# Kernel tuning notes

Measured on AMD Instinct MI355X. Metric: run time of the kernel, lower is better.

Reference implementation:

```python
"""Hybrid bidirectional encoder trunk (DEPTH layers + final RMSNorm) applied with the same weights to two request groups.

Inputs:
  x_prompt (BATCH, SEQ, D_MODEL), x_sample (DEC_BATCH, DEC_SEQ, D_MODEL)
  rel_bias (N_BUCKETS, H_DIFF) shared T5 relative-position bias table, final_norm_g (D_MODEL,)
  per-layer weights stacked with a leading DEPTH axis.
Outputs: (y_prompt (BATCH, SEQ, D_MODEL), y_sample (DEC_BATCH, DEC_SEQ, D_MODEL)).

Layer: x += W_out( sig(g_a) * W_a(DiffAttn(h)) + sig(g_b) * W_b(MLA(h)) ), h = RMSNorm(x)
       x += W_down( silu(conv3(W_up RMSNorm(x))_gate) * conv3(W_up RMSNorm(x))_up )
All q/k/v, latent, rotary-key and gate columns come from one combined input projection.
"""
import math
import jax, jax.numpy as jnp
from jax import lax

D_MODEL = 4096
BATCH = 4
SEQ = 4096
DEPTH = 1
DEC_BATCH = 2
DEC_SEQ = 8192

H_DIFF = D_MODEL // 256
DH_DIFF = 64
V_DIFF = 2 * DH_DIFF
H_MLA = D_MODEL // 256
Q_LORA = 1024
KV_LORA = 512
QK_NOPE = 128
QK_ROPE = 64
V_MLA = 128
ROPE_THETA = 10000.0
N_BUCKETS = 32
MAX_DISTANCE = 128
D_FF = 11008
CONV_WIDTH = 3
Q_BLOCK = 128
EPS = 1e-6

DIFF_Q_COLS = H_DIFF * 2 * DH_DIFF
DIFF_K_COLS = H_DIFF * 2 * DH_DIFF
DIFF_V_COLS = H_DIFF * V_DIFF
MLA_V_COLS = H_MLA * V_MLA
GATE_COLS = 2 * D_MODEL
IN_COLS = DIFF_Q_COLS + DIFF_K_COLS + DIFF_V_COLS + Q_LORA + KV_LORA + QK_ROPE + GATE_COLS
IN_SPLITS = (
    DIFF_Q_COLS,
    DIFF_Q_COLS + DIFF_K_COLS,
    DIFF_Q_COLS + DIFF_K_COLS + DIFF_V_COLS,
    DIFF_Q_COLS + DIFF_K_COLS + DIFF_V_COLS + Q_LORA,
    DIFF_Q_COLS + DIFF_K_COLS + DIFF_V_COLS + Q_LORA + KV_LORA,
    DIFF_Q_COLS + DIFF_K_COLS + DIFF_V_COLS + Q_LORA + KV_LORA + QK_ROPE,
)


def rmsnorm(x, g):
    xf = x.astype(jnp.float32)
    y = xf * lax.rsqrt(jnp.mean(xf * xf, axis=-1, keepdims=True) + EPS) * g.astype(jnp.float32)
    return y.astype(x.dtype)


def t5_bucket(rel):
    nb = N_BUCKETS // 2
    max_exact = nb // 2
    ret = (rel > 0).astype(jnp.int32) * nb
    n = jnp.abs(rel)
    nf = jnp.maximum(n, max_exact).astype(jnp.float32)
    large = max_exact + (jnp.log(nf / max_exact) / math.log(MAX_DISTANCE / max_exact)
                         * (nb - max_exact)).astype(jnp.int32)
    large = jnp.minimum(large, nb - 1)
    return ret + jnp.where(n < max_exact, n, large)


def to_blocks(t):
    b, s = t.shape[0], t.shape[1]
    return t.reshape((b, s // Q_BLOCK, Q_BLOCK) + t.shape[2:]).swapaxes(0, 1)


def from_blocks(t):
    n, b, q = t.shape[0], t.shape[1], t.shape[2]
    return t.swapaxes(0, 1).reshape((b, n * q) + t.shape[3:])


def rope(x, cos, sin):
    xf = x.astype(jnp.float32)
    x1, x2 = jnp.split(xf, 2, axis=-1)
    return jnp.concatenate([x1 * cos - x2 * sin, x1 * sin + x2 * cos], axis=-1).astype(x.dtype)


def diff_attention(q, k, v, lam, rel_bias):
    s_len = k.shape[1]
    scale = DH_DIFF ** -0.5
    kpos = jnp.arange(s_len, dtype=jnp.int32)
    qb = to_blocks(q)
    nblk = qb.shape[0]

    def one(args):
        qi, bi = args
        qpos = bi * Q_BLOCK + jnp.arange(Q_BLOCK, dtype=jnp.int32)
        bias = rel_bias[t5_bucket(kpos[None, :] - qpos[:, None])]
        bias = bias.astype(jnp.float32).transpose(2, 0, 1)
        s = jnp.einsum('bqhcd,bkhcd->bhcqk', qi, k).astype(jnp.float32) * scale
        p = jax.nn.softmax(s + bias[None, :, None], axis=-1)
        a = p[:, :, 0] - lam * p[:, :, 1]
        return jnp.einsum('bhqk,bkhe->bqhe', a.astype(v.dtype), v)

    out = lax.map(one, (qb, jnp.arange(nblk, dtype=jnp.int32)))
    return from_blocks(out)


def mla_attention(q_nope, q_pe, k_nope, k_pe, v):
    scale = (QK_NOPE + QK_ROPE) ** -0.5

    def one(args):
        qn, qp = args
        s = (jnp.einsum('bqhd,bkhd->bhqk', qn, k_nope)
             + jnp.einsum('bqhr,bkr->bhqk', qp, k_pe)).astype(jnp.float32) * scale
        p = jax.nn.softmax(s, axis=-1)
        return jnp.einsum('bhqk,bkhe->bqhe', p.astype(v.dtype), v)

    out = lax.map(one, (to_blocks(q_nope), to_blocks(q_pe)))
    return from_blocks(out)


def depthwise_conv3(h, w, b):
    hp = jnp.pad(h, ((0, 0), (1, 1), (0, 0)))
    return hp[:, :-2] * w[0] + hp[:, 1:-1] * w[1] + hp[:, 2:] * w[2] + b


def encoder_layer(x, layer_idx, rel_bias, rms_attn_g, w_in, lambda_q1, lambda_k1, lambda_q2,
                  lambda_k2, diff_subln_g, mla_q_norm_g, w_mla_q_up, mla_kv_norm_g, w_mla_kv_up,
                  w_branch_a, w_branch_b, w_out, rms_ffn_g, w_ffn_up, conv_w, conv_b, w_ffn_down):
    b, s_len, _ = x.shape
    h = rmsnorm(x, rms_attn_g)
    proj = h @ w_in
    dq, dk, dv, q_lat, kv_lat, k_pe, gates = jnp.split(proj, IN_SPLITS, axis=-1)

    lambda_init = 0.8 - 0.6 * math.exp(-0.3 * layer_idx)
    f32 = jnp.float32
    lam = (jnp.exp(jnp.sum(lambda_q1.astype(f32) * lambda_k1.astype(f32)))
           - jnp.exp(jnp.sum(lambda_q2.astype(f32) * lambda_k2.astype(f32))) + lambda_init)
    a_out = diff_attention(dq.reshape(b, s_len, H_DIFF, 2, DH_DIFF),
                           dk.reshape(b, s_len, H_DIFF, 2, DH_DIFF),
                           dv.reshape(b, s_len, H_DIFF, V_DIFF), lam, rel_bias)
    a_out = rmsnorm(a_out, diff_subln_g) * (1.0 - lambda_init)
    a_out = a_out.astype(x.dtype).reshape(b, s_len, DIFF_V_COLS)

    q = (rmsnorm(q_lat, mla_q_norm_g) @ w_mla_q_up).reshape(b, s_len, H_MLA, QK_NOPE + QK_ROPE)
    q_nope, q_pe = q[..., :QK_NOPE], q[..., QK_NOPE:]
    kv = (rmsnorm(kv_lat, mla_kv_norm_g) @ w_mla_kv_up).reshape(b, s_len, H_MLA, QK_NOPE + V_MLA)
    k_nope, v_mla = kv[..., :QK_NOPE], kv[..., QK_NOPE:]
    pos = jnp.arange(s_len, dtype=jnp.float32)
    inv_freq = ROPE_THETA ** (-jnp.arange(0, QK_ROPE, 2, dtype=jnp.float32) / QK_ROPE)
    ang = pos[:, None] * inv_freq[None, :]
    cos, sin = jnp.cos(ang), jnp.sin(ang)
    q_pe = rope(q_pe, cos[None, :, None, :], sin[None, :, None, :])
    k_pe = rope(k_pe, cos[None], sin[None])
    b_out = mla_attention(q_nope, q_pe, k_nope, k_pe, v_mla).reshape(b, s_len, MLA_V_COLS)

    g_a, g_b = jnp.split(gates, 2, axis=-1)
    merged = jax.nn.sigmoid(g_a) * (a_out @ w_branch_a) + jax.nn.sigmoid(g_b) * (b_out @ w_branch_b)
    x = x + merged @ w_out

    h2 = rmsnorm(x, rms_ffn_g)
    u = depthwise_conv3(h2 @ w_ffn_up, conv_w, conv_b)
    gate, up = jnp.split(u, 2, axis=-1)
    x = x + (jax.nn.silu(gate) * up) @ w_ffn_down
    return x


def setup_inputs(seed: int = 0) -> dict:
    key = jax.random.key(seed)
    ks = jax.random.split(key, 24)
    f32 = jnp.float32
    L = DEPTH

    def nrm(k, shape, fan_in):
        return jax.random.normal(k, shape, f32) * (fan_in ** -0.5)

    def gain(k, shape):
        return 1.0 + 0.02 * jax.random.normal(k, shape, f32)

    return {
        'x_prompt': jax.random.normal(ks[0], (BATCH, SEQ, D_MODEL), f32),
        'x_sample': jax.random.normal(ks[1], (DEC_BATCH, DEC_SEQ, D_MODEL), f32),
        'rel_bias': 0.5 * jax.random.normal(ks[2], (N_BUCKETS, H_DIFF), f32),
        'final_norm_g': gain(ks[3], (D_MODEL,)),
        'rms_attn_g': gain(ks[4], (L, D_MODEL)),
        'w_in': nrm(ks[5], (L, D_MODEL, IN_COLS), D_MODEL),
        'lambda_q1': 0.1 * jax.random.normal(ks[6], (L, DH_DIFF), f32),
        'lambda_k1': 0.1 * jax.random.normal(ks[7], (L, DH_DIFF), f32),
        'lambda_q2': 0.1 * jax.random.normal(ks[8], (L, DH_DIFF), f32),
        'lambda_k2': 0.1 * jax.random.normal(ks[9], (L, DH_DIFF), f32),
        'diff_subln_g': gain(ks[10], (L, V_DIFF)),
        'mla_q_norm_g': gain(ks[11], (L, Q_LORA)),
        'w_mla_q_up': nrm(ks[12], (L, Q_LORA, H_MLA * (QK_NOPE + QK_ROPE)), Q_LORA),
        'mla_kv_norm_g': gain(ks[13], (L, KV_LORA)),
        'w_mla_kv_up': nrm(ks[14], (L, KV_LORA, H_MLA * (QK_NOPE + V_MLA)), KV_LORA),
        'w_branch_a': nrm(ks[15], (L, DIFF_V_COLS, D_MODEL), DIFF_V_COLS),
        'w_branch_b': nrm(ks[16], (L, MLA_V_COLS, D_MODEL), MLA_V_COLS),
        'w_out': nrm(ks[17], (L, D_MODEL, D_MODEL), D_MODEL),
        'rms_ffn_g': gain(ks[18], (L, D_MODEL)),
        'w_ffn_up': nrm(ks[19], (L, D_MODEL, 2 * D_FF), D_MODEL),
        'conv_w': nrm(ks[20], (L, CONV_WIDTH, 2 * D_FF), CONV_WIDTH),
        'conv_b': 0.02 * jax.random.normal(ks[21], (L, 2 * D_FF), f32),
        'w_ffn_down': nrm(ks[22], (L, D_FF, D_MODEL), D_FF),
    }


def reference(x_prompt, x_sample, rel_bias, final_norm_g, rms_attn_g, w_in, lambda_q1, lambda_k1,
              lambda_q2, lambda_k2, diff_subln_g, mla_q_norm_g, w_mla_q_up, mla_kv_norm_g,
              w_mla_kv_up, w_branch_a, w_branch_b, w_out, rms_ffn_g, w_ffn_up, conv_w, conv_b,
              w_ffn_down):
    def trunk(x):
        for l in range(DEPTH):
            x = encoder_layer(x, l, rel_bias, rms_attn_g[l], w_in[l], lambda_q1[l], lambda_k1[l],
                              lambda_q2[l], lambda_k2[l], diff_subln_g[l], mla_q_norm_g[l],
                              w_mla_q_up[l], mla_kv_norm_g[l], w_mla_kv_up[l], w_branch_a[l],
                              w_branch_b[l], w_out[l], rms_ffn_g[l], w_ffn_up[l], conv_w[l],
                              conv_b[l], w_ffn_down[l])
        return rmsnorm(x, final_norm_g)

    y_prompt = trunk(x_prompt)
    y_sample = trunk(x_sample)
    return (y_prompt, y_sample)
```

## Files before the change

kernel.hip:

```cpp
#include <hip/hip_runtime.h>
#include <cstdio>
#include <cstdint>
#include <cmath>

#ifndef I8_IN
#define I8_IN 1
#endif
#ifndef ATT_CINIT
#define ATT_CINIT 1
#endif
constexpr float CS_DIFF = 0.125f * 1.4426950408889634f;
#ifndef CONV_FUSE
#define CONV_FUSE 1
#endif
#ifndef I8_MID
#define I8_MID 1
#endif
#ifndef I8_UP
#define I8_UP 1
#endif
#ifndef FP8_DOWN
#define FP8_DOWN 1
#endif
constexpr float S_WD = 1024.f, S_ACT8 = 8.f;
// ... 38 lines not shown

__device__ __forceinline__ int lane_id_fresh() { unsigned ones = ~0u; asm volatile("" : "+s"(ones)); return (int)__builtin_amdgcn_mbcnt_hi(ones, __builtin_amdgcn_mbcnt_lo(ones, 0u)); }

constexpr int DM = 4096, NTOK = 32768, TG = 8192, NGRP = 4;
constexpr int NIN = 16128;
constexpr int C_DQ = 0, C_DK = 2048, C_DV = 4096, C_QLAT = 6144, C_KVLAT = 7168, C_GATE = 7680, C_KPE = 15872;
constexpr int DFF = 11008, NUP = 22016, NQ = 3072, NKV = 4096;
constexpr float EPS = 1e-6f;

constexpr size_t MiB = 1u << 20;
constexpr size_t WS_CTL = 0, CTL_ZERO_BYTES = 1 * MiB;
constexpr size_t WS_COS = 1 * MiB, WS_SIN = 2 * MiB, WS_BIAS = 3 * MiB, WS_LAM = 3 * MiB + 32768;
constexpr size_t WS_CSIN = 3 * MiB + 65536, WS_CSUP = 3 * MiB + 131072, WS_RSH = 3 * MiB + 262144;
constexpr size_t WS_CSQ = 3 * MiB + 320 * 1024, WS_CSKV = 3 * MiB + 336 * 1024, WS_CSA = 3 * MiB + 352 * 1024, WS_CSB = 3 * MiB + 368 * 1024, WS_CSO = 3 * MiB + 384 * 1024;
constexpr size_t WS_RSQL = 3 * MiB + 400 * 1024, WS_RSKVL = 3 * MiB + 432 * 1024, WS_RSA = 3 * MiB + 464 * 1024, WS_RSB = 3 * MiB + 496 * 1024, WS_RSM = 3 * MiB + 528 * 1024;
constexpr size_t WS_WIN = 4 * MiB, WS_WQ = 130 * MiB, WS_WKV = 136 * MiB, WS_WA = 140 * MiB, WS_WB = 156 * MiB, WS_WO = 172 * MiB, WS_WUP = 204 * MiB, WS_WD = 376 * MiB;
constexpr size_t WS_ACT = 462 * MiB;
constexpr size_t WS_H = WS_ACT, WS_P = WS_ACT + 64 * MiB, WS_Q = WS_ACT + 316 * MiB, WS_KV = WS_ACT + 364 * MiB, WS_AO = WS_ACT + 428 * MiB, WS_BO = WS_ACT + 460 * MiB, WS_MG = WS_ACT + 492 * MiB, WS_STASH = WS_ACT + 556 * MiB;
constexpr size_t WS_Y = WS_ACT + 64 * MiB, WS_ACTV = WS_ACT + 408 * MiB;
constexpr size_t WS_QL8 = WS_ACT + 588 * MiB, WS_KVL8 = WS_ACT + 596 * MiB, WS_AO8 = WS_ACT + 600 * MiB, WS_BO8 = WS_ACT + 616 * MiB, WS_MG8 = WS_ACT + 632 * MiB;
constexpr size_t WS_X1 = WS_ACT + 664 * MiB;
constexpr size_t WS_END = WS_ACT + 728 * MiB;
static_assert(WS_WIN + (size_t)NIN * DM * 2 <= WS_WQ && WS_WUP + (size_t)NUP * DM * 2 <= WS_WD && WS_WD + (size_t)DM * DFF * 2 <= WS_ACT, "weight map");
static_assert(WS_P + (size_t)TG * NIN * 2 <= WS_Q && WS_Y + (size_t)TG * NUP * 2 <= WS_ACTV && WS_ACTV + (size_t)TG * DFF * 2 <= WS_STASH + 32 * MiB, "activation map");

namespace pg8 {
constexpr int BM = 256, BK = 64, HALF = 128, HTB = HALF * BK * 2, STAGE_BYTES = 8 * HTB, NXCD = 8, WGM = 8;
__host__ __device__ __forceinline__ int lds_byte(int r, int c) { const int st = (r >> 4) * 2 + (c >> 5), rr = r & 15, cc = c & 31, ob = rr * 64 + cc * 2; return st * 1024 + (ob ^ (((ob >> 9) & 1) << 5)); }
__host__ __device__ __forceinline__ void stage_rc(int b, int& R, int& C) { const int st = b / 1024, sb = b % 1024, swz = sb ^ (((sb >> 9) & 1) << 5); R = (st >> 1) * 16 + swz / 64; C = (st & 1) * 32 + (swz % 64) / 2; }
__host__ __device__ __forceinline__ int perm32(int rho) { const int n = rho >> 4, i = rho & 15; return 8 * (i >> 2) + 4 * n + (i & 3); }

struct Unit { int pm, pn; };
struct Gemm { const bf16* A; int lda; const bf16* Bt; int M, N, K; };

struct StaticOrder {
    int nM, nN, nwg, G, c;
    __device__ void init(int M, int N, int G_, int c_) { nM = M / BM; nN = N / BM; nwg = nM * nN; G = G_; c = c_; }
    __device__ bool next(int i, Unit& u) const {
        const long L = (long)i * G + c; if (L >= nwg) return false;
// ... 234 lines not shown
#pragma unroll
                for (int mm = 0; mm < 2; ++mm) { const int m = 2 * mh + mm; const size_t off = (size_t)(row0 + ai * HALF + m * 16) * ld + col0;
#pragma unroll
                    for (int bj = 0; bj < 2; ++bj) { const f32x4 o0 = sv[mm][bj][0] + tof(acc[ai][bj][m][0]) * (cv[bj][0] * rsv[mm]), o1 = sv[mm][bj][1] + tof(acc[ai][bj][m][1]) * (cv[bj][1] * rsv[mm]);
                        u32x4 w; w.x = cvt_pk_bf16(o0[0], o0[1]); w.y = cvt_pk_bf16(o0[2], o0[3]); w.z = cvt_pk_bf16(o1[0], o1[1]); w.w = cvt_pk_bf16(o1[2], o1[3]); *(u32x4*)(dst + off + bj * HALF) = w; } }
                asm volatile("" ::: "memory");
            }
    }
};

__device__ __forceinline__ float dpp_from_prev_lane(float v) { return __builtin_bit_cast(float, __builtin_amdgcn_update_dpp(0, __builtin_bit_cast(int, v), 0x121, 0xF, 0xF, false)); }
__device__ __forceinline__ float dpp_from_next_lane(float v) { return __builtin_bit_cast(float, __builtin_amdgcn_update_dpp(0, __builtin_bit_cast(int, v), 0x12F, 0xF, 0xF, false)); }
struct EpiConv {
    unsigned char* act; bf16* yb; const float* cw; const float* cb; const unsigned char* wsb; float oscale;
    template <class AccT> __device__ __forceinline__ void operator()(const AccT (&acc)[2][2][4][2], const Unit& u, int wr, int wc, int fr, int fq) const {
        const float* rs = (const float*)(wsb + WS_RSH); const float* cs = (const float*)(wsb + WS_CSUP);
#pragma unroll
        for (int n = 0; n < 2; ++n) {
            const int ch0 = wc * 32 + 8 * fq + 4 * n, cg = u.pn * 128 + ch0, colg = u.pn * BM + ch0;
            const f32x4 csg = *(const f32x4*)(cs + colg), csu = *(const f32x4*)(cs + colg + HALF), bg = *(const f32x4*)(cb + cg), bu = *(const f32x4*)(cb + DFF + cg);
            f32x4 wg[3], wu[3];
#pragma unroll
            for (int t = 0; t < 3; ++t) { wg[t] = *(const f32x4*)(cw + t * NUP + cg); wu[t] = *(const f32x4*)(cw + t * NUP + DFF + cg); }
#pragma unroll
            for (int ai = 0; ai < 2; ++ai) {
                const int rowb = u.pm * BM + ai * HALF + wr * 64;
                f32x4 yg[4], yu[4];
#pragma unroll
                for (int m = 0; m < 4; ++m) { const float rsv = rs[rowb + 16 * m + fr]; yg[m] = tof(acc[ai][0][m][n]) * (csg * rsv); yu[m] = tof(acc[ai][1][m][n]) * (csu * rsv); }
                if (fr < 2 || fr >= 14) { const bool lo = fr < 2; bf16* yr = yb + ((size_t)(rowb >> 6) * 4 + (lo ? fr : fr - 12)) * NUP + colg;
                    const f32x4 a0 = lo ? yg[0] : yg[3], b0 = lo ? yu[0] : yu[3];
// ... 392 lines not shown
#define P_WDT ((bf16*)(ws + WS_WD))
#define P_COS ((float*)(ws + WS_COS))
#define P_SIN ((float*)(ws + WS_SIN))
#define P_BIAS2 ((float*)(ws + WS_BIAS))
#define P_LAM ((float*)(ws + WS_LAM))
#define P_CSIN ((float*)(ws + WS_CSIN))
#define P_CSUP ((float*)(ws + WS_CSUP))
#define P_RSH ((float*)(ws + WS_RSH))
#define P_QL8 ((unsigned char*)(ws + WS_QL8))
#define P_KVL8 ((unsigned char*)(ws + WS_KVL8))
#define P_AO8 ((unsigned char*)(ws + WS_AO8))
#define P_BO8 ((unsigned char*)(ws + WS_BO8))
#define P_MG8 ((unsigned char*)(ws + WS_MG8))
#define P_X1 ((bf16*)(ws + WS_X1))
#define P_H ((bf16*)(ws + WS_H))
#define P_P ((bf16*)(ws + WS_P))
#define P_Q ((bf16*)(ws + WS_Q))
#define P_KV ((bf16*)(ws + WS_KV))
#define P_AO ((bf16*)(ws + WS_AO))
#define P_BO ((bf16*)(ws + WS_BO))
#define P_MG ((bf16*)(ws + WS_MG))
#define P_STASH ((float*)(ws + WS_STASH))
#define P_Y ((bf16*)(ws + WS_Y))
#define P_ACT ((bf16*)(ws + WS_ACTV))
#define XG() ((g < 2) ? A->in[I_XP] + (size_t)g * TG * DM : A->in[I_XS] + (size_t)(g - 2) * TG * DM)
#define OG() (A->out + (size_t)g * TG * DM)
constexpr int NSTEP_PER_GROUP = I8_MID ? 14 : 12, NSTEPS = NGRP * NSTEP_PER_GROUP;

__global__ void __launch_bounds__(NWAVES * 64, 2) enc_fwd(Args args) {
    extern __shared__ __attribute__((aligned(16))) unsigned char lds[];
    LAS unsigned char* ldsL = (LAS unsigned char*)lds;
    volatile LAS unsigned* MISC = (volatile LAS unsigned*)(ldsL + MISC_OFF);
    const int wave = __builtin_amdgcn_readfirstlane((int)threadIdx.x >> 6);
    const int G = gridDim.x; const int bx = blockIdx.x; const int vcu0 = (G % 8 == 0) ? (bx % 8) * (G / 8) + bx / 8 : bx;
    unsigned char* ws = args.ws;
    unsigned* ctl = (unsigned*)(ws + WS_CTL);
    { const int tid0 = wave * 64 + lane_id_fresh(); for (int u = tid0; u < (LDS_BYTES - RING_BYTES) / 4; u += NWAVES * 64) ((LAS unsigned*)(ldsL + RING_BYTES))[u] = 0u; }
    __syncthreads();
    XcdBarrier bar; bar.bar = ctl + CW_BAR; bar.x = 0; bar.st = nullptr;
#if !MK_PER_STEP_LAUNCH
    bar = xcd_barrier_post(ctl + CW_BAR, MISC + 8, (wave * 64 + lane_id_fresh()) == 0);
#endif
// ... 228 lines not shown
#pragma unroll
                for (int j = 0; j < 8; ++j) { a[j] = *(const u32x4*)(srow + 512 * j);
                    mx = __builtin_fmaxf(mx, __builtin_fmaxf(__builtin_fmaxf(__builtin_fmaxf(__builtin_fabsf(bf_lo(a[j].x)), __builtin_fabsf(bf_hi(a[j].x))), __builtin_fmaxf(__builtin_fabsf(bf_lo(a[j].y)), __builtin_fabsf(bf_hi(a[j].y)))),
                                                      __builtin_fmaxf(__builtin_fmaxf(__builtin_fabsf(bf_lo(a[j].z)), __builtin_fabsf(bf_hi(a[j].z))), __builtin_fmaxf(__builtin_fabsf(bf_lo(a[j].w)), __builtin_fabsf(bf_hi(a[j].w)))))); }
                mx = wave_max(mx); const float inv = mx > 0.f ? 127.f / mx : 0.f; if (lane == 0) ((float*)(ws + WS_RSM))[m] = mx * (1.f / 127.f);
                unsigned char* drow = P_MG8 + (size_t)m * DM + lane * 8;
#pragma unroll
                for (int j = 0; j < 8; ++j) { u32x2 q; q.x = pack4_i8(bf_lo(a[j].x) * inv, bf_hi(a[j].x) * inv, bf_lo(a[j].y) * inv, bf_hi(a[j].y) * inv); q.y = pack4_i8(bf_lo(a[j].z) * inv, bf_hi(a[j].z) * inv, bf_lo(a[j].w) * inv, bf_hi(a[j].w) * inv); *(u32x2*)(drow + 512 * j) = q; }
            }
        }
        SEAM();
#endif

        if (RUN() && EN(7)) { LOCAL_TID();
            pg8::Gemm gm{I8_MID ? (const bf16*)P_MG8 : P_MG, I8_MID ? DM / 2 : DM, P_WOT, TG, DM, I8_MID ? DM / 2 : DM}; pg8::StaticOrder S; S.init(TG, DM, G, bx);
            pg8::EpiResT<I8_MID != 0, false> E{XG(), P_X1, DM, 1.f, ws}; REP_LOOP_GEMM { int l2_ = lane_id_fresh(); asm volatile("" : "+v"(l2_)); pg8::gemm_phase<pg8::EpiResT<I8_MID != 0, false>, I8_MID ? 2 : 0>(ldsL, gm, S, E, wave * 64 + l2_); }
        }
        SEAM();

        if (RUN() && EN(8)) { LOCAL_TID();
            const float* gv = A->in[I_RFG];
            for (int m = gw; m < TG; m += NGW) {
                const u32x2* xr = (const u32x2*)(P_X1 + (size_t)m * DM) + lane; f32x4 v[16]; float s = 0.f;
#pragma unroll
                for (int j = 0; j < 16; ++j) { const u32x2 w = xr[64 * j]; v[j] = (f32x4){bf_lo(w.x), bf_hi(w.x), bf_lo(w.y), bf_hi(w.y)}; s += (v[j].x * v[j].x + v[j].y * v[j].y) + (v[j].z * v[j].z + v[j].w * v[j].w); }
                const float rstd = 1.0f / sqrtf(wave_sum(s) * (1.f / DM) + EPS);
                if (I8_UP) { float mx = 0.f;
#pragma unroll
                    for (int j = 0; j < 16; ++j) { const f32x4 gg = ((const f32x4*)gv)[64 * j + lane]; v[j] = v[j] * rstd * gg; mx = __builtin_fmaxf(__builtin_fmaxf(mx, __builtin_fmaxf(__builtin_fabsf(v[j].x), __builtin_fabsf(v[j].y))), __builtin_fmaxf(__builtin_fabsf(v[j].z), __builtin_fabsf(v[j].w))); }
                    mx = wave_max(mx); const float inv = mx > 0.f ? 127.f / mx : 0.f; if (lane == 0) P_RSH[m] = mx * (1.f / 127.f);
                    unsigned* o4 = (unsigned*)((unsigned char*)P_H + (size_t)m * DM) + lane;
#pragma unroll
                    for (int j = 0; j < 16; ++j) o4[64 * j] = pack4_i8(v[j].x * inv, v[j].y * inv, v[j].z * inv, v[j].w * inv);
                } else {
                u32x2* o8 = (u32x2*)(P_H + (size_t)m * DM) + lane;
#pragma unroll
                for (int j = 0; j < 16; ++j) { const f32x4 gg = ((const f32x4*)gv)[64 * j + lane]; u32x2 w; w.x = cvt_pk_bf16(v[j].x * rstd * gg.x, v[j].y * rstd * gg.y); w.y = cvt_pk_bf16(v[j].z * rstd * gg.z, v[j].w * rstd * gg.w); o8[64 * j] = w; }
                }
            }
        }
        SEAM();

        if (RUN() && EN(9)) { LOCAL_TID();
            pg8::Gemm gm{P_H, I8_UP ? DM / 2 : DM, P_WUPT, TG, NUP, I8_UP ? DM / 2 : DM}; pg8::StaticOrder S; S.init(TG, NUP, G, bx);
#if CONV_FUSE
            static_assert(I8_UP, "CONV_FUSE needs the int8 up GEMM");
            pg8::EpiConv E{(unsigned char*)P_ACT, P_Y, A->in[I_CW], A->in[I_CB], ws, FP8_DOWN ? S_ACT8 : 1.f}; REP_LOOP_GEMM { int l2_ = lane_id_fresh(); asm volatile("" : "+v"(l2_)); pg8::gemm_phase<pg8::EpiConv, 2>(ldsL, gm, S, E, wave * 64 + l2_); }
#else
            pg8::EpiStoreT<I8_UP != 0, WS_RSH, WS_CSUP> E{P_Y, NUP, 0, 0, 1.f, ws}; REP_LOOP_GEMM { int l2_ = lane_id_fresh(); asm volatile("" : "+v"(l2_)); pg8::gemm_phase<pg8::EpiStoreT<I8_UP != 0, WS_RSH, WS_CSUP>, I8_UP ? 2 : 0>(ldsL, gm, S, E, wave * 64 + l2_); }
#endif
        }
        SEAM();

#if CONV_FUSE
        if (RUN() && EN(10)) { LOCAL_TID();
            const float* cw = A->in[I_CW]; const float* cb = A->in[I_CB];
            constexpr int NCB = DFF / 256, NITEM = NCB * (TG / 64) * 2;
            for (int it = gw; it < NITEM; it += NGW) {
                const int cbk = it % NCB, be = it / NCB, b = be >> 1, edge = be & 1, c0 = cbk * 256 + lane * 4, t = b * 64 + (edge ? 63 : 0);
                const int colg = (c0 >> 7) * 256 + (c0 & 127);
                const f32x4 wg0 = *(const f32x4*)(cw + c0), wg1 = *(const f32x4*)(cw + NUP + c0), wg2 = *(const f32x4*)(cw + 2 * NUP + c0), bg = *(const f32x4*)(cb + c0);
                const f32x4 wu0 = *(const f32x4*)(cw + DFF + c0), wu1 = *(const f32x4*)(cw + NUP + DFF + c0), wu2 = *(const f32x4*)(cw + 2 * NUP + DFF + c0), bu = *(const f32x4*)(cb + DFF + c0);
                auto ldyb = [&](int blk, int slot, f32x4& yg, f32x4& yu) {
                    const bf16* p = P_Y + ((size_t)blk * 4 + slot) * NUP + colg; const u32x2 a = *(const u32x2*)p, bb = *(const u32x2*)(p + 128);
                    yg = (f32x4){bf_lo(a.x), bf_hi(a.x), bf_lo(a.y), bf_hi(a.y)}; yu = (f32x4){bf_lo(bb.x), bf_hi(bb.x), bf_lo(bb.y), bf_hi(bb.y)}; };
                const f32x4 z = (f32x4){0.f, 0.f, 0.f, 0.f};
                f32x4 pg = z, pu = z, cg, cu, ng = z, nu = z;
                if (edge == 0) { ldyb(b, 0, cg, cu); ldyb(b, 1, ng, nu); if ((t & posmask) != 0) ldyb(b - 1, 3, pg, pu); }
                else { ldyb(b, 3, cg, cu); ldyb(b, 2, pg, pu); if (((t + 1) & posmask) != 0) ldyb(b + 1, 0, ng, nu); }
                const f32x4 ug = wg0 * pg + wg1 * cg + wg2 * ng + bg, uu = wu0 * pu + wu1 * cu + wu2 * nu + bu;
                float a[4];
#pragma unroll
                for (int j = 0; j < 4; ++j) a[j] = ug[j] * fast_sigmoid(ug[j]) * uu[j];
                if (FP8_DOWN) *(unsigned*)((unsigned char*)P_ACT + (size_t)t * DFF + c0) = pack4_fp8(a[0] * S_ACT8, a[1] * S_ACT8, a[2] * S_ACT8, a[3] * S_ACT8);
                else { u32x2 w; w.x = cvt_pk_bf16(a[0], a[1]); w.y = cvt_pk_bf16(a[2], a[3]); *(u32x2*)(P_ACT + (size_t)t * DFF + c0) = w; }
            }
        }
#else
        if (RUN() && EN(10)) { LOCAL_TID();
            const float* cw = A->in[I_CW]; const float* cb = A->in[I_CB];
            constexpr int RCH = 64, NCB = DFF / 256, NITEM = NCB * (TG / RCH);
            for (int it = gw; it < NITEM; it += NGW) {
                const int cbk = it % NCB, rc = it / NCB, c0 = cbk * 256 + lane * 4, t0 = rc * RCH;
                f32x4 wg0 = *(const f32x4*)(cw + c0), wg1 = *(const f32x4*)(cw + NUP + c0), wg2 = *(const f32x4*)(cw + 2 * NUP + c0), bg = *(const f32x4*)(cb + c0);
                f32x4 wu0 = *(const f32x4*)(cw + DFF + c0), wu1 = *(const f32x4*)(cw + NUP + DFF + c0), wu2 = *(const f32x4*)(cw + 2 * NUP + DFF + c0), bu = *(const f32x4*)(cb + DFF + c0);
                auto ldrow = [&](int t, f32x4& yg, f32x4& yu) {
                    const u32x2 a = *(const u32x2*)(P_Y + (size_t)t * NUP + c0), b = *(const u32x2*)(P_Y + (size_t)t * NUP + DFF + c0);
                    yg = (f32x4){bf_lo(a.x), bf_hi(a.x), bf_lo(a.y), bf_hi(a.y)}; yu = (f32x4){bf_lo(b.x), bf_hi(b.x), bf_lo(b.y), bf_hi(b.y)}; };
                const f32x4 z = (f32x4){0.f, 0.f, 0.f, 0.f};
                f32x4 pg = z, pu = z, cg, cu, ng, nu;
                if ((t0 & posmask) != 0) ldrow(t0 - 1, pg, pu);
                ldrow(t0, cg, cu);
#pragma unroll 4
                for (int t = t0; t < t0 + RCH; ++t) {
                    if (((t + 1) & posmask) != 0) ldrow(t + 1, ng, nu); else { ng = z; nu = z; }
                    const f32x4 ug = wg0 * pg + wg1 * cg + wg2 * ng + bg, uu = wu0 * pu + wu1 * cu + wu2 * nu + bu;
                    float a[4];
#pragma unroll
                    for (int j = 0; j < 4; ++j) a[j] = ug[j] * fast_sigmoid(ug[j]) * uu[j];
                    if (FP8_DOWN) *(unsigned*)((unsigned char*)P_ACT + (size_t)t * DFF + c0) = pack4_fp8(a[0] * S_ACT8, a[1] * S_ACT8, a[2] * S_ACT8, a[3] * S_ACT8);
                    else { u32x2 w; w.x = cvt_pk_bf16(a[0], a[1]); w.y = cvt_pk_bf16(a[2], a[3]); *(u32x2*)(P_ACT + (size_t)t * DFF + c0) = w; }
                    pg = cg; pu = cu; cg = ng; cu = nu;
                }
            }
        }
#endif
        SEAM();

        if (RUN() && EN(11)) { LOCAL_TID();
            pg8::Gemm gm{P_ACT, FP8_DOWN ? DFF / 2 : DFF, P_WDT, TG, DM, FP8_DOWN ? DFF / 2 : DFF}; pg8::StaticOrder S; S.init(TG, DM, G, bx);
            pg8::EpiResT<false, true> E{P_X1, P_X1, DM, FP8_DOWN ? 1.f / (S_WD * S_ACT8) : 1.f, ws}; { int l2_ = lane_id_fresh(); asm volatile("" : "+v"(l2_)); pg8::gemm_phase<pg8::EpiResT<false, true>, FP8_DOWN ? 1 : 0>(ldsL, gm, S, E, wave * 64 + l2_); }
        }
        SEAM();

        if (RUN() && EN(12)) { LOCAL_TID();
            const float* gv = A->in[I_FNG];
            for (int m = gw; m < TG; m += NGW) {
                const u32x2* xr = (const u32x2*)(P_X1 + (size_t)m * DM) + lane; f32x4* orow = (f32x4*)(OG() + (size_t)m * DM) + lane; f32x4 v[16]; float s = 0.f;
#pragma unroll
                for (int j = 0; j < 16; ++j) { const u32x2 w = xr[64 * j]; v[j] = (f32x4){bf_lo(w.x), bf_hi(w.x), bf_lo(w.y), bf_hi(w.y)}; s += (v[j].x * v[j].x + v[j].y * v[j].y) + (v[j].z * v[j].z + v[j].w * v[j].w); }
                const float rstd = 1.0f / sqrtf(wave_sum(s) * (1.f / DM) + EPS);
#pragma unroll
                for (int j = 0; j < 16; ++j) { const f32x4 gg = ((const f32x4*)gv)[64 * j + lane]; orow[64 * j] = v[j] * rstd * gg; }
            }
        }
        SEAM();
    }
#undef RUN
#undef SEAM
}

extern "C" void kernel_launch(void* const* d_in, const int* in_sizes, int n_in, void* d_out, int out_size, void* d_ws, size_t ws_size, hipStream_t stream) {
    static int grid = 0;
    if (grid == 0) {
        if (n_in != 23 || out_size != NTOK * DM || ws_size < WS_END) { fprintf(stderr, "kernel_launch: unexpected shapes: n_in %d out %d ws %zu (need %zu)\n", n_in, out_size, ws_size, (size_t)WS_END); grid = -1; return; }
        int dev = 0, cus = 0, per_cu = 0;
        if (hipGetDevice(&dev) != hipSuccess || hipDeviceGetAttribute(&cus, hipDeviceAttributeMultiprocessorCount, dev) != hipSuccess) { grid = -1; return; }
        if (hipFuncSetAttribute((const void*)enc_fwd, hipFuncAttributeMaxDynamicSharedMemorySize, LDS_BYTES) != hipSuccess) { fprintf(stderr, "kernel_launch: hipFuncSetAttribute failed\n"); grid = -1; return; }
        if (hipOccupancyMaxActiveBlocksPerMultiprocessor(&per_cu, (const void*)enc_fwd, NWAVES * 64, LDS_BYTES) != hipSuccess || per_cu < 1) { fprintf(stderr, "kernel_launch: occupancy query says %d\n", per_cu); per_cu = 1; }
        (void)hipGetLastError();
        grid = cus;
    }
// ... 16 lines not shown
```

Baseline: 13.46 ms.

## Run FFN stages once over all tokens instead of per request group

The FFN RMSNorm, up-projection GEMM with fused conv, conv edge fixup, down GEMM and final norm move out of the per-group loop and run once over all 32768 tokens. The attention part still runs per group and writes the residual into a group slice of X1. The workspace map is recomputed from the actual weight byte sizes so the larger all-token buffers fit. This removes four times as many grid-wide barriers and gives the GEMMs larger M for better tile balance and weight reuse, at the cost of much larger intermediate buffers and more L2 pressure.

```diff
diff --git a/kernel.hip b/kernel.hip
--- a/kernel.hip
+++ b/kernel.hip
@@ -76,15 +76,19 @@
 constexpr size_t WS_CSIN = 3 * MiB + 65536, WS_CSUP = 3 * MiB + 131072, WS_RSH = 3 * MiB + 262144;
 constexpr size_t WS_CSQ = 3 * MiB + 320 * 1024, WS_CSKV = 3 * MiB + 336 * 1024, WS_CSA = 3 * MiB + 352 * 1024, WS_CSB = 3 * MiB + 368 * 1024, WS_CSO = 3 * MiB + 384 * 1024;
 constexpr size_t WS_RSQL = 3 * MiB + 400 * 1024, WS_RSKVL = 3 * MiB + 432 * 1024, WS_RSA = 3 * MiB + 464 * 1024, WS_RSB = 3 * MiB + 496 * 1024, WS_RSM = 3 * MiB + 528 * 1024;
-constexpr size_t WS_WIN = 4 * MiB, WS_WQ = 130 * MiB, WS_WKV = 136 * MiB, WS_WA = 140 * MiB, WS_WB = 156 * MiB, WS_WO = 172 * MiB, WS_WUP = 204 * MiB, WS_WD = 376 * MiB;
-constexpr size_t WS_ACT = 462 * MiB;
+constexpr size_t EB_IN = I8_IN ? 1 : 2, EB_UP = I8_UP ? 1 : 2, EB_MID = I8_MID ? 1 : 2, EB_DN = FP8_DOWN ? 1 : 2;
+constexpr size_t WS_WIN = 4 * MiB, WS_WQ = WS_WIN + (size_t)NIN * DM * EB_IN, WS_WKV = WS_WQ + (size_t)NQ * 1024 * EB_MID, WS_WA = WS_WKV + (size_t)NKV * 512 * EB_MID, WS_WB = WS_WA + (size_t)DM * 2048 * EB_MID,
+                 WS_WO = WS_WB + (size_t)DM * 2048 * EB_MID, WS_WUP = WS_WO + (size_t)DM * DM * EB_MID, WS_WD = WS_WUP + (size_t)NUP * DM * EB_UP, WS_WEND = WS_WD + (size_t)DM * DFF * EB_DN;
+constexpr size_t WS_ACT = (WS_WEND + MiB - 1) / MiB * MiB;
 constexpr size_t WS_H = WS_ACT, WS_P = WS_ACT + 64 * MiB, WS_Q = WS_ACT + 316 * MiB, WS_KV = WS_ACT + 364 * MiB, WS_AO = WS_ACT + 428 * MiB, WS_BO = WS_ACT + 460 * MiB, WS_MG = WS_ACT + 492 * MiB, WS_STASH = WS_ACT + 556 * MiB;
-constexpr size_t WS_Y = WS_ACT + 64 * MiB, WS_ACTV = WS_ACT + 408 * MiB;
 constexpr size_t WS_QL8 = WS_ACT + 588 * MiB, WS_KVL8 = WS_ACT + 596 * MiB, WS_AO8 = WS_ACT + 600 * MiB, WS_BO8 = WS_ACT + 616 * MiB, WS_MG8 = WS_ACT + 632 * MiB;
-constexpr size_t WS_X1 = WS_ACT + 664 * MiB;
-constexpr size_t WS_END = WS_ACT + 728 * MiB;
-static_assert(WS_WIN + (size_t)NIN * DM * 2 <= WS_WQ && WS_WUP + (size_t)NUP * DM * 2 <= WS_WD && WS_WD + (size_t)DM * DFF * 2 <= WS_ACT, "weight map");
-static_assert(WS_P + (size_t)TG * NIN * 2 <= WS_Q && WS_Y + (size_t)TG * NUP * 2 <= WS_ACTV && WS_ACTV + (size_t)TG * DFF * 2 <= WS_STASH + 32 * MiB, "activation map");
+constexpr size_t WS_MIX_END = WS_ACT + 664 * MiB;
+static_assert(WS_P + (size_t)TG * NIN * 2 <= WS_Q, "mixer map");
+constexpr size_t WS_HF = WS_ACT, WS_Y = WS_HF + (size_t)NTOK * DM * EB_UP, WS_ACTV = WS_Y + (size_t)(NTOK / 64) * 4 * NUP * 2, WS_FFN_END = WS_ACTV + (size_t)NTOK * DFF * EB_DN;
+constexpr size_t WS_X1 = ((WS_MIX_END > WS_FFN_END ? WS_MIX_END : WS_FFN_END) + MiB - 1) / MiB * MiB;
+constexpr size_t WS_END = WS_X1 + (size_t)NTOK * DM * 2;
+constexpr size_t WS_RSHF = 3 * MiB + 576 * 1024;
+static_assert(WS_RSM + 32768 <= WS_RSHF && WS_RSHF + (size_t)NTOK * 4 <= 4 * MiB, "scale arrays");
 
 namespace pg8 {
 constexpr int BM = 256, BK = 64, HALF = 128, HTB = HALF * BK * 2, STAGE_BYTES = 8 * HTB, NXCD = 8, WGM = 8;
@@ -349,7 +353,7 @@
 struct EpiConv {
     unsigned char* act; bf16* yb; const float* cw; const float* cb; const unsigned char* wsb; float oscale;
     template <class AccT> __device__ __forceinline__ void operator()(const AccT (&acc)[2][2][4][2], const Unit& u, int wr, int wc, int fr, int fq) const {
-        const float* rs = (const float*)(wsb + WS_RSH); const float* cs = (const float*)(wsb + WS_CSUP);
+        const float* rs = (const float*)(wsb + WS_RSHF); const float* cs = (const float*)(wsb + WS_CSUP);
 #pragma unroll
         for (int n = 0; n < 2; ++n) {
             const int ch0 = wc * 32 + 8 * fq + 4 * n, cg = u.pn * 128 + ch0, colg = u.pn * BM + ch0;
@@ -772,6 +776,8 @@
 #define P_MG8 ((unsigned char*)(ws + WS_MG8))
 #define P_X1 ((bf16*)(ws + WS_X1))
 #define P_H ((bf16*)(ws + WS_H))
+#define P_HF ((unsigned char*)(ws + WS_HF))
+#define P_RSHF ((float*)(ws + WS_RSHF))
 #define P_P ((bf16*)(ws + WS_P))
 #define P_Q ((bf16*)(ws + WS_Q))
 #define P_KV ((bf16*)(ws + WS_KV))
@@ -783,7 +789,7 @@
 #define P_ACT ((bf16*)(ws + WS_ACTV))
 #define XG() ((g < 2) ? A->in[I_XP] + (size_t)g * TG * DM : A->in[I_XS] + (size_t)(g - 2) * TG * DM)
 #define OG() (A->out + (size_t)g * TG * DM)
-constexpr int NSTEP_PER_GROUP = I8_MID ? 14 : 12, NSTEPS = NGRP * NSTEP_PER_GROUP;
+constexpr int NSTEP_PER_GROUP = I8_MID ? 9 : 7, NSTEPS = NGRP * NSTEP_PER_GROUP + 5;
 
 __global__ void __launch_bounds__(NWAVES * 64, 2) enc_fwd(Args args) {
     extern __shared__ __attribute__((aligned(16))) unsigned char lds[];
@@ -1042,118 +1048,120 @@
 
         if (RUN() && EN(7)) { LOCAL_TID();
             pg8::Gemm gm{I8_MID ? (const bf16*)P_MG8 : P_MG, I8_MID ? DM / 2 : DM, P_WOT, TG, DM, I8_MID ? DM / 2 : DM}; pg8::StaticOrder S; S.init(TG, DM, G, bx);
-            pg8::EpiResT<I8_MID != 0, false> E{XG(), P_X1, DM, 1.f, ws}; REP_LOOP_GEMM { int l2_ = lane_id_fresh(); asm volatile("" : "+v"(l2_)); pg8::gemm_phase<pg8::EpiResT<I8_MID != 0, false>, I8_MID ? 2 : 0>(ldsL, gm, S, E, wave * 64 + l2_); }
+            pg8::EpiResT<I8_MID != 0, false> E{XG(), P_X1 + (size_t)g * TG * DM, DM, 1.f, ws}; REP_LOOP_GEMM { int l2_ = lane_id_fresh(); asm volatile("" : "+v"(l2_)); pg8::gemm_phase<pg8::EpiResT<I8_MID != 0, false>, I8_MID ? 2 : 0>(ldsL, gm, S, E, wave * 64 + l2_); }
         }
         SEAM();
 
-        if (RUN() && EN(8)) { LOCAL_TID();
-            const float* gv = A->in[I_RFG];
-            for (int m = gw; m < TG; m += NGW) {
-                const u32x2* xr = (const u32x2*)(P_X1 + (size_t)m * DM) + lane; f32x4 v[16]; float s = 0.f;
-#pragma unroll
-                for (int j = 0; j < 16; ++j) { const u32x2 w = xr[64 * j]; v[j] = (f32x4){bf_lo(w.x), bf_hi(w.x), bf_lo(w.y), bf_hi(w.y)}; s += (v[j].x * v[j].x + v[j].y * v[j].y) + (v[j].z * v[j].z + v[j].w * v[j].w); }
-                const float rstd = 1.0f / sqrtf(wave_sum(s) * (1.f / DM) + EPS);
-                if (I8_UP) { float mx = 0.f;
-#pragma unroll
-                    for (int j = 0; j < 16; ++j) { const f32x4 gg = ((const f32x4*)gv)[64 * j + lane]; v[j] = v[j] * rstd * gg; mx = __builtin_fmaxf(__builtin_fmaxf(mx, __builtin_fmaxf(__builtin_fabsf(v[j].x), __builtin_fabsf(v[j].y))), __builtin_fmaxf(__builtin_fabsf(v[j].z), __builtin_fabsf(v[j].w))); }
-                    mx = wave_max(mx); const float inv = mx > 0.f ? 127.f / mx : 0.f; if (lane == 0) P_RSH[m] = mx * (1.f / 127.f);
-                    unsigned* o4 = (unsigned*)((unsigned char*)P_H + (size_t)m * DM) + lane;
-#pragma unroll
-                    for (int j = 0; j < 16; ++j) o4[64 * j] = pack4_i8(v[j].x * inv, v[j].y * inv, v[j].z * inv, v[j].w * inv);
-                } else {
-                u32x2* o8 = (u32x2*)(P_H + (size_t)m * DM) + lane;
-#pragma unroll
-                for (int j = 0; j < 16; ++j) { const f32x4 gg = ((const f32x4*)gv)[64 * j + lane]; u32x2 w; w.x = cvt_pk_bf16(v[j].x * rstd * gg.x, v[j].y * rstd * gg.y); w.y = cvt_pk_bf16(v[j].z * rstd * gg.z, v[j].w * rstd * gg.w); o8[64 * j] = w; }
-                }
+    }
+
+    if (RUN() && EN(8)) { LOCAL_TID();
+        const float* gv = A->in[I_RFG];
+        for (int m = gw; m < NTOK; m += NGW) {
+            const u32x2* xr = (const u32x2*)(P_X1 + (size_t)m * DM) + lane; f32x4 v[16]; float s = 0.f;
+#pragma unroll
+            for (int j = 0; j < 16; ++j) { const u32x2 w = xr[64 * j]; v[j] = (f32x4){bf_lo(w.x), bf_hi(w.x), bf_lo(w.y), bf_hi(w.y)}; s += (v[j].x * v[j].x + v[j].y * v[j].y) + (v[j].z * v[j].z + v[j].w * v[j].w); }
+            const float rstd = 1.0f / sqrtf(wave_sum(s) * (1.f / DM) + EPS);
+            if (I8_UP) { float mx = 0.f;
+#pragma unroll
+                for (int j = 0; j < 16; ++j) { const f32x4 gg = ((const f32x4*)gv)[64 * j + lane]; v[j] = v[j] * rstd * gg; mx = __builtin_fmaxf(__builtin_fmaxf(mx, __builtin_fmaxf(__builtin_fabsf(v[j].x), __builtin_fabsf(v[j].y))), __builtin_fmaxf(__builtin_fabsf(v[j].z), __builtin_fabsf(v[j].w))); }
+                mx = wave_max(mx); const float inv = mx > 0.f ? 127.f / mx : 0.f; if (lane == 0) P_RSHF[m] = mx * (1.f / 127.f);
+                unsigned* o4 = (unsigned*)(P_HF + (size_t)m * DM) + lane;
+#pragma unroll
+                for (int j = 0; j < 16; ++j) o4[64 * j] = pack4_i8(v[j].x * inv, v[j].y * inv, v[j].z * inv, v[j].w * inv);
+            } else {
+            u32x2* o8 = (u32x2*)(P_H + (size_t)m * DM) + lane;
+#pragma unroll
+            for (int j = 0; j < 16; ++j) { const f32x4 gg = ((const f32x4*)gv)[64 * j + lane]; u32x2 w; w.x = cvt_pk_bf16(v[j].x * rstd * gg.x, v[j].y * rstd * gg.y); w.y = cvt_pk_bf16(v[j].z * rstd * gg.z, v[j].w * rstd * gg.w); o8[64 * j] = w; }
             }
         }
-        SEAM();
-
-        if (RUN() && EN(9)) { LOCAL_TID();
-            pg8::Gemm gm{P_H, I8_UP ? DM / 2 : DM, P_WUPT, TG, NUP, I8_UP ? DM / 2 : DM}; pg8::StaticOrder S; S.init(TG, NUP, G, bx);
+    }
+    SEAM();
+
+    if (RUN() && EN(9)) { LOCAL_TID();
+        pg8::Gemm gm{(const bf16*)P_HF, DM / 2, P_WUPT, NTOK, NUP, DM / 2}; pg8::StaticOrder S; S.init(NTOK, NUP, G, bx);
 #if CONV_FUSE
-            static_assert(I8_UP, "CONV_FUSE needs the int8 up GEMM");
-            pg8::EpiConv E{(unsigned char*)P_ACT, P_Y, A->in[I_CW], A->in[I_CB], ws, FP8_DOWN ? S_ACT8 : 1.f}; REP_LOOP_GEMM { int l2_ = lane_id_fresh(); asm volatile("" : "+v"(l2_)); pg8::gemm_phase<pg8::EpiConv, 2>(ldsL, gm, S, E, wave * 64 + l2_); }
+        static_assert(I8_UP && CONV_FUSE, "the all-token FFN stage needs the fused conv epilogue (int8 up GEMM)");
+        pg8::EpiConv E{(unsigned char*)P_ACT, P_Y, A->in[I_CW], A->in[I_CB], ws, FP8_DOWN ? S_ACT8 : 1.f}; REP_LOOP_GEMM { int l2_ = lane_id_fresh(); asm volatile("" : "+v"(l2_)); pg8::gemm_phase<pg8::EpiConv, 2>(ldsL, gm, S, E, wave * 64 + l2_); }
 #else
-            pg8::EpiStoreT<I8_UP != 0, WS_RSH, WS_CSUP> E{P_Y, NUP, 0, 0, 1.f, ws}; REP_LOOP_GEMM { int l2_ = lane_id_fresh(); asm volatile("" : "+v"(l2_)); pg8::gemm_phase<pg8::EpiStoreT<I8_UP != 0, WS_RSH, WS_CSUP>, I8_UP ? 2 : 0>(ldsL, gm, S, E, wave * 64 + l2_); }
-#endif
-        }
-        SEAM();
+        pg8::EpiStoreT<I8_UP != 0, WS_RSH, WS_CSUP> E{P_Y, NUP, 0, 0, 1.f, ws}; REP_LOOP_GEMM { int l2_ = lane_id_fresh(); asm volatile("" : "+v"(l2_)); pg8::gemm_phase<pg8::EpiStoreT<I8_UP != 0, WS_RSH, WS_CSUP>, I8_UP ? 2 : 0>(ldsL, gm, S, E, wave * 64 + l2_); }
+#endif
+    }
+    SEAM();
 
 #if CONV_FUSE
-        if (RUN() && EN(10)) { LOCAL_TID();
-            const float* cw = A->in[I_CW]; const float* cb = A->in[I_CB];
-            constexpr int NCB = DFF / 256, NITEM = NCB * (TG / 64) * 2;
-            for (int it = gw; it < NITEM; it += NGW) {
-                const int cbk = it % NCB, be = it / NCB, b = be >> 1, edge = be & 1, c0 = cbk * 256 + lane * 4, t = b * 64 + (edge ? 63 : 0);
-                const int colg = (c0 >> 7) * 256 + (c0 & 127);
-                const f32x4 wg0 = *(const f32x4*)(cw + c0), wg1 = *(const f32x4*)(cw + NUP + c0), wg2 = *(const f32x4*)(cw + 2 * NUP + c0), bg = *(const f32x4*)(cb + c0);
-                const f32x4 wu0 = *(const f32x4*)(cw + DFF + c0), wu1 = *(const f32x4*)(cw + NUP + DFF + c0), wu2 = *(const f32x4*)(cw + 2 * NUP + DFF + c0), bu = *(const f32x4*)(cb + DFF + c0);
-                auto ldyb = [&](int blk, int slot, f32x4& yg, f32x4& yu) {
-                    const bf16* p = P_Y + ((size_t)blk * 4 + slot) * NUP + colg; const u32x2 a = *(const u32x2*)p, bb = *(const u32x2*)(p + 128);
-                    yg = (f32x4){bf_lo(a.x), bf_hi(a.x), bf_lo(a.y), bf_hi(a.y)}; yu = (f32x4){bf_lo(bb.x), bf_hi(bb.x), bf_lo(bb.y), bf_hi(bb.y)}; };
-                const f32x4 z = (f32x4){0.f, 0.f, 0.f, 0.f};
-                f32x4 pg = z, pu = z, cg, cu, ng = z, nu = z;
-                if (edge == 0) { ldyb(b, 0, cg, cu); ldyb(b, 1, ng, nu); if ((t & posmask) != 0) ldyb(b - 1, 3, pg, pu); }
-                else { ldyb(b, 3, cg, cu); ldyb(b, 2, pg, pu); if (((t + 1) & posmask) != 0) ldyb(b + 1, 0, ng, nu); }
+    if (RUN() && EN(10)) { LOCAL_TID();
+        const float* cw = A->in[I_CW]; const float* cb = A->in[I_CB];
+        constexpr int NCB = DFF / 256, NITEM = NCB * (NTOK / 64) * 2;
+        for (int it = gw; it < NITEM; it += NGW) {
+            const int cbk = it % NCB, be = it / NCB, b = be >> 1, edge = be & 1, c0 = cbk * 256 + lane * 4, t = b * 64 + (edge ? 63 : 0);
+            const int posmask = (t < NTOK / 2) ? 4095 : 8191;
+            const int colg = (c0 >> 7) * 256 + (c0 & 127);
+            const f32x4 wg0 = *(const f32x4*)(cw + c0), wg1 = *(const f32x4*)(cw + NUP + c0), wg2 = *(const f32x4*)(cw + 2 * NUP + c0), bg = *(const f32x4*)(cb + c0);
+            const f32x4 wu0 = *(const f32x4*)(cw + DFF + c0), wu1 = *(const f32x4*)(cw + NUP + DFF + c0), wu2 = *(const f32x4*)(cw + 2 * NUP + DFF + c0), bu = *(const f32x4*)(cb + DFF + c0);
+            auto ldyb = [&](int blk, int slot, f32x4& yg, f32x4& yu) {
+                const bf16* p = P_Y + ((size_t)blk * 4 + slot) * NUP + colg; const u32x2 a = *(const u32x2*)p, bb = *(const u32x2*)(p + 128);
+                yg = (f32x4){bf_lo(a.x), bf_hi(a.x), bf_lo(a.y), bf_hi(a.y)}; yu = (f32x4){bf_lo(bb.x), bf_hi(bb.x), bf_lo(bb.y), bf_hi(bb.y)}; };
+            const f32x4 z = (f32x4){0.f, 0.f, 0.f, 0.f};
+            f32x4 pg = z, pu = z, cg, cu, ng = z, nu = z;
+            if (edge == 0) { ldyb(b, 0, cg, cu); ldyb(b, 1, ng, nu); if ((t & posmask) != 0) ldyb(b - 1, 3, pg, pu); }
+            else { ldyb(b, 3, cg, cu); ldyb(b, 2, pg, pu); if (((t + 1) & posmask) != 0) ldyb(b + 1, 0, ng, nu); }
+            const f32x4 ug = wg0 * pg + wg1 * cg + wg2 * ng + bg, uu = wu0 * pu + wu1 * cu + wu2 * nu + bu;
+            float a[4];
+#pragma unroll
+            for (int j = 0; j < 4; ++j) a[j] = ug[j] * fast_sigmoid(ug[j]) * uu[j];
+            if (FP8_DOWN) *(unsigned*)((unsigned char*)P_ACT + (size_t)t * DFF + c0) = pack4_fp8(a[0] * S_ACT8, a[1] * S_ACT8, a[2] * S_ACT8, a[3] * S_ACT8);
+            else { u32x2 w; w.x = cvt_pk_bf16(a[0], a[1]); w.y = cvt_pk_bf16(a[2], a[3]); *(u32x2*)(P_ACT + (size_t)t * DFF + c0) = w; }
+        }
+    }
+#else
+    if (RUN() && EN(10)) { LOCAL_TID();
+        const float* cw = A->in[I_CW]; const float* cb = A->in[I_CB];
+        constexpr int RCH = 64, NCB = DFF / 256, NITEM = NCB * (TG / RCH);
+        for (int it = gw; it < NITEM; it += NGW) {
+            const int cbk = it % NCB, rc = it / NCB, c0 = cbk * 256 + lane * 4, t0 = rc * RCH;
+            f32x4 wg0 = *(const f32x4*)(cw + c0), wg1 = *(const f32x4*)(cw + NUP + c0), wg2 = *(const f32x4*)(cw + 2 * NUP + c0), bg = *(const f32x4*)(cb + c0);
+            f32x4 wu0 = *(const f32x4*)(cw + DFF + c0), wu1 = *(const f32x4*)(cw + NUP + DFF + c0), wu2 = *(const f32x4*)(cw + 2 * NUP + DFF + c0), bu = *(const f32x4*)(cb + DFF + c0);
+            auto ldrow = [&](int t, f32x4& yg, f32x4& yu) {
+                const u32x2 a = *(const u32x2*)(P_Y + (size_t)t * NUP + c0), b = *(const u32x2*)(P_Y + (size_t)t * NUP + DFF + c0);
+                yg = (f32x4){bf_lo(a.x), bf_hi(a.x), bf_lo(a.y), bf_hi(a.y)}; yu = (f32x4){bf_lo(b.x), bf_hi(b.x), bf_lo(b.y), bf_hi(b.y)}; };
+            const f32x4 z = (f32x4){0.f, 0.f, 0.f, 0.f};
+            f32x4 pg = z, pu = z, cg, cu, ng, nu;
+            if ((t0 & posmask) != 0) ldrow(t0 - 1, pg, pu);
+            ldrow(t0, cg, cu);
+#pragma unroll 4
+            for (int t = t0; t < t0 + RCH; ++t) {
+                if (((t + 1) & posmask) != 0) ldrow(t + 1, ng, nu); else { ng = z; nu = z; }
                 const f32x4 ug = wg0 * pg + wg1 * cg + wg2 * ng + bg, uu = wu0 * pu + wu1 * cu + wu2 * nu + bu;
                 float a[4];
 #pragma unroll
                 for (int j = 0; j < 4; ++j) a[j] = ug[j] * fast_sigmoid(ug[j]) * uu[j];
                 if (FP8_DOWN) *(unsigned*)((unsigned char*)P_ACT + (size_t)t * DFF + c0) = pack4_fp8(a[0] * S_ACT8, a[1] * S_ACT8, a[2] * S_ACT8, a[3] * S_ACT8);
                 else { u32x2 w; w.x = cvt_pk_bf16(a[0], a[1]); w.y = cvt_pk_bf16(a[2], a[3]); *(u32x2*)(P_ACT + (size_t)t * DFF + c0) = w; }
+                pg = cg; pu = cu; cg = ng; cu = nu;
             }
         }
-#else
-        if (RUN() && EN(10)) { LOCAL_TID();
-            const float* cw = A->in[I_CW]; const float* cb = A->in[I_CB];
-            constexpr int RCH = 64, NCB = DFF / 256, NITEM = NCB * (TG / RCH);
-            for (int it = gw; it < NITEM; it += NGW) {
-                const int cbk = it % NCB, rc = it / NCB, c0 = cbk * 256 + lane * 4, t0 = rc * RCH;
-                f32x4 wg0 = *(const f32x4*)(cw + c0), wg1 = *(const f32x4*)(cw + NUP + c0), wg2 = *(const f32x4*)(cw + 2 * NUP + c0), bg = *(const f32x4*)(cb + c0);
-                f32x4 wu0 = *(const f32x4*)(cw + DFF + c0), wu1 = *(const f32x4*)(cw + NUP + DFF + c0), wu2 = *(const f32x4*)(cw + 2 * NUP + DFF + c0), bu = *(const f32x4*)(cb + DFF + c0);
-                auto ldrow = [&](int t, f32x4& yg, f32x4& yu) {
-                    const u32x2 a = *(const u32x2*)(P_Y + (size_t)t * NUP + c0), b = *(const u32x2*)(P_Y + (size_t)t * NUP + DFF + c0);
-                    yg = (f32x4){bf_lo(a.x), bf_hi(a.x), bf_lo(a.y), bf_hi(a.y)}; yu = (f32x4){bf_lo(b.x), bf_hi(b.x), bf_lo(b.y), bf_hi(b.y)}; };
-                const f32x4 z = (f32x4){0.f, 0.f, 0.f, 0.f};
-                f32x4 pg = z, pu = z, cg, cu, ng, nu;
-                if ((t0 & posmask) != 0) ldrow(t0 - 1, pg, pu);
-                ldrow(t0, cg, cu);
-#pragma unroll 4
-                for (int t = t0; t < t0 + RCH; ++t) {
-                    if (((t + 1) & posmask) != 0) ldrow(t + 1, ng, nu); else { ng = z; nu = z; }
-                    const f32x4 ug = wg0 * pg + wg1 * cg + wg2 * ng + bg, uu = wu0 * pu + wu1 * cu + wu2 * nu + bu;
-                    float a[4];
-#pragma unroll
-                    for (int j = 0; j < 4; ++j) a[j] = ug[j] * fast_sigmoid(ug[j]) * uu[j];
-                    if (FP8_DOWN) *(unsigned*)((unsigned char*)P_ACT + (size_t)t * DFF + c0) = pack4_fp8(a[0] * S_ACT8, a[1] * S_ACT8, a[2] * S_ACT8, a[3] * S_ACT8);
-                    else { u32x2 w; w.x = cvt_pk_bf16(a[0], a[1]); w.y = cvt_pk_bf16(a[2], a[3]); *(u32x2*)(P_ACT + (size_t)t * DFF + c0) = w; }
-                    pg = cg; pu = cu; cg = ng; cu = nu;
-                }
-            }
-        }
-#endif
-        SEAM();
-
-        if (RUN() && EN(11)) { LOCAL_TID();
-            pg8::Gemm gm{P_ACT, FP8_DOWN ? DFF / 2 : DFF, P_WDT, TG, DM, FP8_DOWN ? DFF / 2 : DFF}; pg8::StaticOrder S; S.init(TG, DM, G, bx);
-            pg8::EpiResT<false, true> E{P_X1, P_X1, DM, FP8_DOWN ? 1.f / (S_WD * S_ACT8) : 1.f, ws}; { int l2_ = lane_id_fresh(); asm volatile("" : "+v"(l2_)); pg8::gemm_phase<pg8::EpiResT<false, true>, FP8_DOWN ? 1 : 0>(ldsL, gm, S, E, wave * 64 + l2_); }
-        }
-        SEAM();
-
-        if (RUN() && EN(12)) { LOCAL_TID();
-            const float* gv = A->in[I_FNG];
-            for (int m = gw; m < TG; m += NGW) {
-                const u32x2* xr = (const u32x2*)(P_X1 + (size_t)m * DM) + lane; f32x4* orow = (f32x4*)(OG() + (size_t)m * DM) + lane; f32x4 v[16]; float s = 0.f;
-#pragma unroll
-                for (int j = 0; j < 16; ++j) { const u32x2 w = xr[64 * j]; v[j] = (f32x4){bf_lo(w.x), bf_hi(w.x), bf_lo(w.y), bf_hi(w.y)}; s += (v[j].x * v[j].x + v[j].y * v[j].y) + (v[j].z * v[j].z + v[j].w * v[j].w); }
-                const float rstd = 1.0f / sqrtf(wave_sum(s) * (1.f / DM) + EPS);
-#pragma unroll
-                for (int j = 0; j < 16; ++j) { const f32x4 gg = ((const f32x4*)gv)[64 * j + lane]; orow[64 * j] = v[j] * rstd * gg; }
-            }
-        }
-        SEAM();
-    }
+    }
+#endif
+    SEAM();
+
+    if (RUN() && EN(11)) { LOCAL_TID();
+        pg8::Gemm gm{P_ACT, FP8_DOWN ? DFF / 2 : DFF, P_WDT, NTOK, DM, FP8_DOWN ? DFF / 2 : DFF}; pg8::StaticOrder S; S.init(NTOK, DM, G, bx);
+        pg8::EpiResT<false, true> E{P_X1, P_X1, DM, FP8_DOWN ? 1.f / (S_WD * S_ACT8) : 1.f, ws}; { int l2_ = lane_id_fresh(); asm volatile("" : "+v"(l2_)); pg8::gemm_phase<pg8::EpiResT<false, true>, FP8_DOWN ? 1 : 0>(ldsL, gm, S, E, wave * 64 + l2_); }
+    }
+    SEAM();
+
+    if (RUN() && EN(12)) { LOCAL_TID();
+        const float* gv = A->in[I_FNG];
+        for (int m = gw; m < NTOK; m += NGW) {
+            const u32x2* xr = (const u32x2*)(P_X1 + (size_t)m * DM) + lane; f32x4* orow = (f32x4*)(A->out + (size_t)m * DM) + lane; f32x4 v[16]; float s = 0.f;
+#pragma unroll
+            for (int j = 0; j < 16; ++j) { const u32x2 w = xr[64 * j]; v[j] = (f32x4){bf_lo(w.x), bf_hi(w.x), bf_lo(w.y), bf_hi(w.y)}; s += (v[j].x * v[j].x + v[j].y * v[j].y) + (v[j].z * v[j].z + v[j].w * v[j].w); }
+            const float rstd = 1.0f / sqrtf(wave_sum(s) * (1.f / DM) + EPS);
+#pragma unroll
+            for (int j = 0; j < 16; ++j) { const f32x4 gg = ((const f32x4*)gv)[64 * j + lane]; orow[64 * j] = v[j] * rstd * gg; }
+        }
+    }
+    SEAM();
 #undef RUN
 #undef SEAM
 }
```

Result: faster. 13.18 ms (-2.1%).
